# Kernel tuning notes

Measured on AMD Instinct MI355X. Metric: run time of the kernel, lower is better.

Reference implementation:

```python
"""Two layers of a hybrid autoregressive decoder trunk.

Layer i uses token mixer (i mod 2): layer 0 is a causal multi-scale pooling mixer
(PoolFormer style), layer 1 is MoBA block-sparse attention with learned top-k block
choice and a T5 relative-position bias. Every mixer is followed by a dense squared-ReLU
MLP. Every sub-layer is pre-RMSNorm, adaLN-modulated (shift, scale, gate) by a
per-sequence conditioning vector c, and added to the residual stream. A final RMSNorm
is applied at the end.

Inputs:  x (BATCH, SEQ, D_MODEL) float32, c (BATCH, D_MODEL) float32, plus parameters.
Output:  (BATCH, SEQ, D_MODEL).
"""
import math
import jax, jax.numpy as jnp
from jax import lax

D_MODEL = 1024
BATCH = 4
SEQ = 8192
DEPTH = 2

N_MIXERS = 2
N_POOL_LAYERS = (DEPTH + 1) // 2
N_MOBA_LAYERS = DEPTH // 2
POOL_WINDOWS = (2, 4, 8, 16)
N_POOL_GROUPS = len(POOL_WINDOWS)
POOL_GROUP = D_MODEL // N_POOL_GROUPS
HEAD_DIM = 64
N_HEADS = D_MODEL // HEAD_DIM
MOBA_BLOCK = 256
MOBA_TOPK = 3
Q_CHUNK = 128
NUM_BUCKETS = 32
MAX_DISTANCE = 1024
D_FF = 4 * D_MODEL
EPS = 1e-6


def rmsnorm(x, g):
    xf = x.astype(jnp.float32)
    y = xf * lax.rsqrt(jnp.mean(xf * xf, axis=-1, keepdims=True) + EPS)
    return (y * g.astype(jnp.float32)).astype(x.dtype)


def modulate(h, shift, scale):
    return h * (1 + scale[:, None, :]) + shift[:, None, :]


def t5_bucket(dist):
    """Causal (unidirectional) T5 bucket of a non-negative int32 distance."""
    max_exact = NUM_BUCKETS // 2
    nf = jnp.maximum(dist, 1).astype(jnp.float32)
    large = max_exact + (jnp.log(nf / max_exact) / math.log(MAX_DISTANCE / max_exact)
                         * (NUM_BUCKETS - max_exact)).astype(jnp.int32)
    large = jnp.minimum(large, NUM_BUCKETS - 1)
    return jnp.where(dist < max_exact, dist, large)


def pool_mixer(h, w_pool, pool_scale):
    """Causal multi-scale pooling: per channel group g, trailing mean over POOL_WINDOWS[g]
    positions (count excludes positions before the sequence start) minus the token,
    then a per-group linear map and a per-channel scale."""
    B, S, D = h.shape
    hf = h.astype(jnp.float32)
    cs = jnp.concatenate([jnp.zeros((B, 1, D), jnp.float32), jnp.cumsum(hf, axis=1)], axis=1)
    t = jnp.arange(S)
    groups = []
    for g, w in enumerate(POOL_WINDOWS):
        sl = slice(g * POOL_GROUP, (g + 1) * POOL_GROUP)
        cs_g = cs[:, :, sl]
        lo = jnp.maximum(t + 1 - w, 0)
        win_sum = cs_g[:, 1:] - jnp.take(cs_g, lo, axis=1)
        cnt = jnp.minimum(t + 1, w).astype(jnp.float32)[None, :, None]
        groups.append(win_sum / cnt - hf[:, :, sl])
    pooled = jnp.stack(groups, axis=2)
    y = jnp.einsum('bsgi,gio->bsgo', pooled, w_pool.astype(jnp.float32)).reshape(B, S, D)
    return (y * pool_scale.astype(jnp.float32)).astype(h.dtype)


def moba_attention(h, w_qkv, w_o, rel_bias):
    """MoBA: per head, each query scores every fully-past key block by q . mean(k_block),
    keeps the top min(3, #past blocks) plus its own block (causal inside), and attends
    over the gathered blocks' keys/values with a T5 relative-position bias."""
    B, S, D = h.shape
    H, Dh, BL = N_HEADS, HEAD_DIM, MOBA_BLOCK
    qkv = h @ w_qkv
    q, k, v = jnp.split(qkv, 3, axis=-1)
    q = q.reshape(B, S, H, Dh).transpose(0, 2, 1, 3)
    k = k.reshape(B, S, H, Dh).transpose(0, 2, 1, 3)
    v = v.reshape(B, S, H, Dh).transpose(0, 2, 1, 3)
    nb = -(-S // BL)
    pad = nb * BL - S
    kb = jnp.pad(k, ((0, 0), (0, 0), (0, pad), (0, 0))).reshape(B, H, nb, BL, Dh)
    vb = jnp.pad(v, ((0, 0), (0, 0), (0, pad), (0, 0))).reshape(B, H, nb, BL, Dh)
    kmean = jnp.mean(kb.astype(jnp.float32), axis=3)
    top = min(MOBA_TOPK, nb - 1)
    scale = HEAD_DIM ** -0.5
    rb = rel_bias.astype(jnp.float32)
    rbT = rb.T
    bi = jnp.arange(B)[:, None, None]
    hi = jnp.arange(H)[None, :, None]
    hi4 = jnp.arange(H)[None, :, None, None]
    n_chunks = S // Q_CHUNK

    def chunk_fn(ci):
        s0 = ci * Q_CHUNK
        qf = lax.dynamic_slice_in_dim(q, s0, Q_CHUNK, axis=2).astype(jnp.float32)
        tq = s0 + jnp.arange(Q_CHUNK)
        own = s0 // BL
        k_own = lax.dynamic_index_in_dim(kb, own, axis=2, keepdims=False)
        v_own = lax.dynamic_index_in_dim(vb, own, axis=2, keepdims=False)
        dist_own = tq[:, None] - (own * BL + jnp.arange(BL))[None, :]
        bias_own = rb[t5_bucket(jnp.maximum(dist_own, 0))].transpose(2, 0, 1)[None]
        logit_own = jnp.einsum('bhqd,bhkd->bhqk', qf, k_own.astype(jnp.float32)) * scale + bias_own
        logit_own = jnp.where((dist_own >= 0)[None, None], logit_own, -jnp.inf)
        logits = []
        sel = []
        if top > 0:
            gate = jnp.einsum('bhqd,bhnd->bhqn', qf, kmean)
            past = jnp.arange(nb) < own
            gate = jnp.where(past[None, None, None], gate, -jnp.inf)
            _, idx = lax.top_k(gate, top)
            for r in range(top):
                idx_r = idx[..., r]
                k_sel = kb[bi, hi, idx_r]
                kpos = idx_r[..., None] * BL + jnp.arange(BL)
                dist = tq[None, None, :, None] - kpos
                bias_r = rbT[hi4, t5_bucket(jnp.maximum(dist, 0))]
                lg = jnp.einsum('bhqd,bhqkd->bhqk', qf, k_sel.astype(jnp.float32)) * scale + bias_r
                lg = jnp.where((idx_r < own)[..., None], lg, -jnp.inf)
                logits.append(lg)
                sel.append(idx_r)
        logits.append(logit_own)
        p = jax.nn.softmax(jnp.concatenate(logits, axis=-1), axis=-1)
        out = jnp.einsum('bhqk,bhkd->bhqd', p[..., top * BL:], v_own.astype(jnp.float32))
        for r in range(top):
            v_sel = vb[bi, hi, sel[r]]
            out = out + jnp.einsum('bhqk,bhqkd->bhqd', p[..., r * BL:(r + 1) * BL],
                                   v_sel.astype(jnp.float32))
        return out.astype(h.dtype)

    o = lax.map(chunk_fn, jnp.arange(n_chunks))
    o = o.transpose(1, 0, 3, 2, 4).reshape(B, S, D)
    return o @ w_o


def squared_relu_mlp(h, w_up, w_down):
    a = jax.nn.relu(h @ w_up)
    return (a * a) @ w_down


def setup_inputs(seed: int = 0) -> dict:
    key = jax.random.key(seed)
    ks = jax.random.split(key, 16)
    f32 = jnp.float32
    D = D_MODEL
    nrm = lambda k, shape, s: jax.random.normal(k, shape, f32) * s
    return {
        "x": nrm(ks[0], (BATCH, SEQ, D), 1.0),
        "c": nrm(ks[1], (BATCH, D), 1.0),
        "rel_bias": nrm(ks[2], (NUM_BUCKETS, N_HEADS), 0.5),
        "w_mod": nrm(ks[3], (DEPTH, D, 6 * D), 0.5 * D ** -0.5),
        "b_mod": nrm(ks[4], (DEPTH, 6 * D), 0.02),
        "norm_mix": 1.0 + nrm(ks[5], (DEPTH, D), 0.02),
        "norm_mlp": 1.0 + nrm(ks[6], (DEPTH, D), 0.02),
        "w_pool": nrm(ks[7], (N_POOL_LAYERS, N_POOL_GROUPS, POOL_GROUP, POOL_GROUP), POOL_GROUP ** -0.5),
        "pool_scale": 1.0 + nrm(ks[8], (N_POOL_LAYERS, D), 0.05),
        "w_qkv": nrm(ks[9], (N_MOBA_LAYERS, D, 3 * D), D ** -0.5),
        "w_o": nrm(ks[10], (N_MOBA_LAYERS, D, D), D ** -0.5),
        "w_up": nrm(ks[11], (DEPTH, D, D_FF), D ** -0.5),
        "w_down": nrm(ks[12], (DEPTH, D_FF, D), D_FF ** -0.5),
        "norm_final": 1.0 + nrm(ks[13], (D,), 0.02),
    }


def reference(x, c, rel_bias, w_mod, b_mod, norm_mix, norm_mlp, w_pool, pool_scale,
              w_qkv, w_o, w_up, w_down, norm_final):
    c_act = jax.nn.silu(c)
    for i in range(DEPTH):
        mod = c_act @ w_mod[i] + b_mod[i]
        sh1, sc1, g1, sh2, sc2, g2 = jnp.split(mod, 6, axis=-1)
        h = modulate(rmsnorm(x, norm_mix[i]), sh1, sc1)
        if i % N_MIXERS == 0:
            y = pool_mixer(h, w_pool[i // N_MIXERS], pool_scale[i // N_MIXERS])
        else:
            y = moba_attention(h, w_qkv[i // N_MIXERS], w_o[i // N_MIXERS], rel_bias)
        x = x + g1[:, None, :] * y
        h = modulate(rmsnorm(x, norm_mlp[i]), sh2, sc2)
        x = x + g2[:, None, :] * squared_relu_mlp(h, w_up[i], w_down[i])
    return rmsnorm(x, norm_final)
```

## Files before the change

### kernel.hip

```cpp
#include <hip/hip_runtime.h>
#include <cstdio>
#include <cstdint>

__device__ __forceinline__ float shx(float v, int m, int lane) { return __builtin_bit_cast(float, __builtin_amdgcn_ds_bpermute((lane ^ m) << 2, __builtin_bit_cast(int, v))); }
__device__ __forceinline__ unsigned shup(unsigned v, int o, int lane) { return (unsigned)__builtin_amdgcn_ds_bpermute(((lane - o) & 63) << 2, (int)v); }
__device__ __forceinline__ int lane_id() { unsigned z = 0u; asm volatile("" : "+s"(z)); return (int)__builtin_amdgcn_mbcnt_hi(~0u, __builtin_amdgcn_mbcnt_lo(~0u, z)); }

namespace pg8 {
#define PG8_LAS __attribute__((address_space(3)))
#define PG8_GAS __attribute__((address_space(1)))
typedef unsigned short bf16_t;
typedef short bf16x8 __attribute__((ext_vector_type(8)));
typedef float f32x4 __attribute__((ext_vector_type(4)));
typedef unsigned u32x4 __attribute__((ext_vector_type(4)));
constexpr int BM = 256, BK = 64, HALF = 128, HTB = HALF * BK * 2, STAGE_BYTES = 8 * HTB, NXCD = 8, WGM = 8;

__host__ __device__ __forceinline__ int lds_byte(int r, int c) { const int st = (r >> 4) * 2 + (c >> 5), rr = r & 15, cc = c & 31, ob = rr * 64 + cc * 2; return st * 1024 + (ob ^ (((ob >> 9) & 1) << 5)); }
__host__ __device__ __forceinline__ void stage_rc(int b, int& R, int& C) { const int st = b / 1024, sb = b % 1024, swz = sb ^ (((sb >> 9) & 1) << 5); R = (st >> 1) * 16 + swz / 64; C = (st & 1) * 32 + (swz % 64) / 2; }
__host__ __device__ __forceinline__ int perm32(int rho) { const int n = rho >> 4, i = rho & 15; return 8 * (i >> 2) + 4 * n + (i & 3); }

struct Unit { int pm, pn; };
struct Gemm { const PG8_GAS bf16_t* A; const PG8_GAS bf16_t* Bt; int M, N, K, lda, a_pn_off; };

struct StaticOrder {
// ... 144 lines not shown
        float rs[2][4];
#pragma unroll
        for (int ai = 0; ai < 2; ++ai)
#pragma unroll
            for (int m = 0; m < 4; ++m) rs[ai][m] = row_rstd(SS, row0 + ai * HALF + m * 16, fq, fr);
#pragma unroll
        for (int bj = 0; bj < 2; ++bj) {
            const f32x4 bv0 = *(const PG8_GAS f32x4*)(bias + (size_t)b * 3072 + colb + bj * HALF), bv1 = *(const PG8_GAS f32x4*)(bias + (size_t)b * 3072 + colb + bj * HALF + 4);
            f32x4 cs0 = {0.f, 0.f, 0.f, 0.f}, cs1 = cs0;
#pragma unroll
            for (int ai = 0; ai < 2; ++ai)
#pragma unroll
                for (int m = 0; m < 4; ++m) { f32x4 v0 = acc[ai][bj][m][0] * rs[ai][m] + bv0, v1 = acc[ai][bj][m][1] * rs[ai][m] + bv1;
                    cs0 += v0; cs1 += v1; v0 = v0 * sc; v1 = v1 * sc;
                    u32x4 w; w.x = cvt_pk_bf16(v0[0], v0[1]); w.y = cvt_pk_bf16(v0[2], v0[3]); w.z = cvt_pk_bf16(v1[0], v1[1]); w.w = cvt_pk_bf16(v1[2], v1[3]);
                    *(PG8_GAS u32x4*)(base + (size_t)(row0 + ai * HALF + m * 16) * 1024 + colt + bj * HALF) = w; }
            if (t == 1) {
#pragma unroll
                for (int o = 1; o < 16; o <<= 1) {
#pragma unroll
                    for (int j = 0; j < 4; ++j) { cs0[j] += shx(cs0[j], o, fq * 16 + fr); cs1[j] += shx(cs1[j], o, fq * 16 + fr); } }
                if (fr == 0) { PG8_GAS float* kp = KMP + ((size_t)u.pm * 2 + wr) * 1024 + colt + bj * HALF; *(f32x4*)kp = cs0; *(PG8_GAS f32x4*)(kp + 4) = cs1; }
            }
        }
    }
};

template <class Epi, class Sched, bool ALIGN_EPI>
__device__ __forceinline__ void gemm_phase(PG8_LAS unsigned char* lds, const Gemm g, const Sched& S, const Epi& E, int wave_id) {
    int tid = wave_id * 64 + lane_id(); asm volatile("" : "+v"(tid));
    const int wid = __builtin_amdgcn_readfirstlane(tid >> 6), lane = tid & 63, wr = wid >> 2, wc = wid & 3, fr = lane & 15, fq = lane >> 4;
// ... 88 lines not shown
constexpr float EPS = 1e-6f;
constexpr float LOG2E = 1.4426950408889634f;

constexpr size_t MiB = 1u << 20;
constexpr size_t WS_CTL = 0, CTL_ZERO_BYTES = 1 * MiB;
constexpr size_t WS_MOD = 1 * MiB;
constexpr size_t WS_BIAS_UP0 = WS_MOD + 256 * 1024;
constexpr size_t WS_BIAS_QKV = WS_BIAS_UP0 + 64 * 1024;
constexpr size_t WS_BIAS_UP1 = WS_BIAS_QKV + 64 * 1024;
constexpr size_t WS_KMP = 2 * MiB;
constexpr size_t WS_SS = 3 * MiB;
constexpr size_t WS_WPOOL = 6 * MiB, WS_WQKV = 8 * MiB, WS_WO = 14 * MiB, WS_WUP0 = 16 * MiB, WS_WUP1 = 24 * MiB, WS_WDN0 = 32 * MiB, WS_WDN1 = 40 * MiB;
constexpr size_t WS_XNA = 48 * MiB, WS_XNB = 112 * MiB;
constexpr size_t WS_HB = 176 * MiB;
constexpr size_t WS_Q = 176 * MiB, WS_K = 240 * MiB, WS_V = 304 * MiB;
constexpr size_t WS_PL = 402 * MiB;
constexpr size_t WS_CNT = 410 * MiB;
constexpr size_t WS_KBM = 411 * MiB;
constexpr size_t WS_POB = 48 * MiB;
constexpr size_t WS_SEG = 368 * MiB;
constexpr size_t WS_XR = 432 * MiB;
constexpr size_t WS_END = 496 * MiB;
constexpr int CW_BAR = 4096;
constexpr int CW_FIN = 24576;
constexpr int CW_TOT = 16384;

constexpr int RING_OFF = 0, RING_BYTES = 131072;
constexpr int LDSCTL_OFF = RING_BYTES, MISC_OFF = LDSCTL_OFF + 320;
constexpr int LDS_BYTES = 151552;

#define GAS __attribute__((address_space(1)))
#define LAS __attribute__((address_space(3)))
typedef unsigned short bf16;
typedef unsigned v4u __attribute__((ext_vector_type(4)));
typedef unsigned v2u __attribute__((ext_vector_type(2)));
typedef float f32x4 __attribute__((ext_vector_type(4)));
typedef GAS unsigned gu32;
// ... 65 lines not shown
    __syncthreads();
}

struct Args { const GAS float* in[14]; GAS float* out; GAS unsigned char* ws; };
struct Frame {
    LAS unsigned char* lds; int tid, lane, wave, vcu, G;
    const GAS float *x, *c, *rel_bias, *w_mod, *b_mod, *norm_mix, *norm_mlp, *w_pool, *pool_scale, *w_qkv, *w_o, *w_up, *w_down, *norm_final;
    GAS float* out; GAS unsigned char* ws;
};
__device__ __forceinline__ float wave_sum(float v) {
#pragma unroll
    for (int o = 1; o < 64; o <<= 1) v += __shfl_xor(v, o);
    return v;
}

__device__ __forceinline__ void p0_transpose_item(const GAS float* W, int K, int N, GAS bf16* WT, int row_off, LAS float* scr, int item, int lane) {
    const int nblk = N / 32, kb = item / nblk, nb = item % nblk, k0 = 64 * kb, n0 = 32 * nb;
    { f32x4 t[8];
#pragma unroll
      for (int i = 0; i < 8; ++i) t[i] = *(const GAS f32x4*)(W + (size_t)(k0 + 8 * i + (lane >> 3)) * N + n0 + 4 * (lane & 7));
#pragma unroll
      for (int i = 0; i < 8; ++i) { LAS float* d = scr + (8 * i + (lane >> 3)) * 33 + 4 * (lane & 7); d[0] = t[i][0]; d[1] = t[i][1]; d[2] = t[i][2]; d[3] = t[i][3]; } }
    LDS_WAIT(); asm volatile("" ::: "memory");
    const int c = lane & 7;
#pragma unroll
    for (int j = 0; j < 4; ++j) { const int n = (lane >> 3) + 8 * j; const LAS float* s = scr + (8 * c) * 33 + n;
        v4u o; o.x = pk2(s[0 * 33], s[1 * 33]); o.y = pk2(s[2 * 33], s[3 * 33]); o.z = pk2(s[4 * 33], s[5 * 33]); o.w = pk2(s[6 * 33], s[7 * 33]);
        *(GAS v4u*)(WT + (size_t)(row_off + n0 + n) * K + k0 + 8 * c) = o; }
    LDS_WAIT(); asm volatile("" ::: "memory");
}
__device__ __forceinline__ void p0_prologue(Frame& F) {
    if (F.vcu < 192) {
        LAS float* cact = (LAS float*)(F.lds + 67584);
        LAS float* red = (LAS float*)(F.lds + 67584 + 16384);
        const int l = F.vcu / 96, j0 = (F.vcu % 96) * 64;
        for (int i = F.tid; i < 4096; i += NWAVES * 64) { const float v = F.c[i]; cact[i] = v / (1.f + __expf(-v)); }
        __syncthreads();
        const int sub = F.lane >> 4, c4 = F.lane & 15;
        f32x4 a0 = {0.f, 0.f, 0.f, 0.f}, a1 = a0, a2 = a0, a3 = a0;
        const GAS float* wb = F.w_mod + (size_t)l * 1024 * 6144 + j0 + 4 * c4;
#pragma unroll 4
        for (int it = 0; it < 32; ++it) { const int k = 32 * it + 4 * F.wave + sub; const f32x4 wv = *(const GAS f32x4*)(wb + (size_t)k * 6144);
            a0 += wv * cact[k]; a1 += wv * cact[1024 + k]; a2 += wv * cact[2048 + k]; a3 += wv * cact[3072 + k]; }
#pragma unroll
        for (int j = 0; j < 4; ++j) { a0[j] += __shfl_xor(a0[j], 16); a0[j] += __shfl_xor(a0[j], 32); a1[j] += __shfl_xor(a1[j], 16); a1[j] += __shfl_xor(a1[j], 32);
            a2[j] += __shfl_xor(a2[j], 16); a2[j] += __shfl_xor(a2[j], 32); a3[j] += __shfl_xor(a3[j], 16); a3[j] += __shfl_xor(a3[j], 32); }
        if (sub == 0) { LAS f32x4* r4 = (LAS f32x4*)(red + F.wave * 256); r4[0 * 16 + c4] = a0; r4[1 * 16 + c4] = a1; r4[2 * 16 + c4] = a2; r4[3 * 16 + c4] = a3; }
        __syncthreads();
        if (F.tid < 256) { const int b = F.tid >> 6, col = F.tid & 63; float s = 0.f;
#pragma unroll
            for (int w = 0; w < 8; ++w) s += red[w * 256 + b * 64 + col];
            ((GAS float*)(F.ws + WS_MOD))[(l * 4 + b) * 6144 + j0 + col] = s + F.b_mod[l * 6144 + j0 + col]; }
    }
    LAS float* scr = (LAS float*)(F.lds + RING_OFF + F.wave * 8448);
    const int gw = F.vcu * NWAVES + F.wave, NGW = F.G * NWAVES;
    constexpr int I_POOL = 4 * 32, I_QKV = 16 * 96, I_O = 16 * 32, I_UP = 16 * 128, I_DN = 64 * 32;
    constexpr int NITEMS = I_POOL + I_QKV + I_O + 2 * I_UP + 2 * I_DN;
    for (int it = gw; it < NITEMS; it += NGW) {
        int r = it;
        if (r < I_POOL) { const int g = r / 32; p0_transpose_item(F.w_pool + (size_t)g * 65536, 256, 256, (GAS bf16*)(F.ws + WS_WPOOL), g * 256, scr, r % 32, F.lane); continue; } r -= I_POOL;
        if (r < I_QKV) { p0_transpose_item(F.w_qkv, D, NQKV, (GAS bf16*)(F.ws + WS_WQKV), 0, scr, r, F.lane); continue; } r -= I_QKV;
        if (r < I_O) { p0_transpose_item(F.w_o, D, D, (GAS bf16*)(F.ws + WS_WO), 0, scr, r, F.lane); continue; } r -= I_O;
        if (r < 2 * I_UP) { const int l = r / I_UP; p0_transpose_item(F.w_up + (size_t)l * D * FF, D, FF, (GAS bf16*)(F.ws + (l ? WS_WUP1 : WS_WUP0)), 0, scr, r % I_UP, F.lane); continue; } r -= 2 * I_UP;
        { const int l = r / I_DN; p0_transpose_item(F.w_down + (size_t)l * FF * D, FF, D, (GAS bf16*)(F.ws + (l ? WS_WDN1 : WS_WDN0)), 0, scr, r % I_DN, F.lane); }
    }
}

__device__ __forceinline__ void p1_bias(Frame& F) {
    const int gw = F.vcu * NWAVES + F.wave, NGW = F.G * NWAVES;
    const GAS float* MOD = (const GAS float*)(F.ws + WS_MOD);
    for (int it = gw; it < 4096 + 3072 + 4096; it += NGW) {
        const GAS bf16* wt; const GAS float* sh; GAS float* dst; int n, N;
        if (it < 4096) { n = it; N = 4096; wt = (const GAS bf16*)(F.ws + WS_WUP0); sh = MOD + 3072; dst = (GAS float*)(F.ws + WS_BIAS_UP0); }
        else if (it < 4096 + 3072) { n = it - 4096; N = 3072; wt = (const GAS bf16*)(F.ws + WS_WQKV); sh = MOD + 4 * 6144; dst = (GAS float*)(F.ws + WS_BIAS_QKV); }
        else { n = it - 7168; N = 4096; wt = (const GAS bf16*)(F.ws + WS_WUP1); sh = MOD + 4 * 6144 + 3072; dst = (GAS float*)(F.ws + WS_BIAS_UP1); }
        const v4u w0 = *(const GAS v4u*)(wt + (size_t)n * 1024 + F.lane * 16), w1 = *(const GAS v4u*)(wt + (size_t)n * 1024 + F.lane * 16 + 8);
        float wf[16];
#pragma unroll
        for (int j = 0; j < 4; ++j) { wf[2 * j] = __builtin_bit_cast(float, w0[j] << 16); wf[2 * j + 1] = __builtin_bit_cast(float, w0[j] & 0xffff0000u);
            wf[8 + 2 * j] = __builtin_bit_cast(float, w1[j] << 16); wf[8 + 2 * j + 1] = __builtin_bit_cast(float, w1[j] & 0xffff0000u); }
// ... 75 lines not shown
typedef float f32x16 __attribute__((ext_vector_type(16)));
typedef float f32x2_t __attribute__((ext_vector_type(2)));
typedef __bf16 bf16x2_t __attribute__((ext_vector_type(2)));
typedef LAS const char* lds_cptr;
constexpr int L_K = 0, L_V = 32768, L_LUT = 132096, L_QI = 141312, L_CUM = 142336, L_PRE = 142592;
constexpr int LUTN = 2304;
__device__ __forceinline__ int crow(int r, int hi) { return (r & 3) + 8 * (r >> 2) + 4 * hi; }
__device__ __forceinline__ unsigned cvtpk(float lo, float hi) { f32x2_t v = {lo, hi}; bf16x2_t b = __builtin_convertvector(v, bf16x2_t); return __builtin_bit_cast(unsigned, b); }
__device__ __forceinline__ s16x4 vtr(lds_cptr p) { return __builtin_bit_cast(s16x4, __builtin_amdgcn_ds_read_tr16_b64_v4i16((LAS v4i16_t*)p)); }
__device__ __forceinline__ float swap_add(float v) { auto rr = __builtin_amdgcn_permlane32_swap(__float_as_uint(v), __float_as_uint(v), false, false); return __uint_as_float(rr[0]) + __uint_as_float(rr[1]); }

__device__ __forceinline__ void load_kv(LAS unsigned char* lds, const GAS bf16* Kb, const GAS bf16* Vb, int b, int h, int n, int w, int lane) {
#pragma unroll
    for (int t = 0; t < 4; ++t) {
        const size_t kr = (size_t)b * SEQ + n * BLK + 64 * t + lane, vr = (size_t)b * SEQ + n * BLK + 64 * t + 16 * (w & 3) + (lane >> 2);
        const v4u kv = *(const GAS v4u*)(Kb + kr * D + h * 64 + w * 8);
        const v4u vv = *(const GAS v4u*)(Vb + vr * D + h * 64 + (w >> 2) * 32 + (lane & 3) * 8);
        *(LAS v4u*)(lds + L_K + t * 8192 + w * 1024 + lane * 16) = kv;
        *(LAS v4u*)(lds + L_V + t * 8192 + w * 1024 + lane * 16) = vv;
    }
}
__device__ __forceinline__ void build_lut(LAS unsigned char* lds, const GAS float* rel_bias, int h, int tid) {
    for (int i = tid; i < LUTN; i += NWAVES * 64) ((LAS float*)(lds + L_LUT))[i] = (i <= 2047) ? rel_bias[t5_bucket(2047 - i) * NH + h] * LOG2E : 0.f;
}
__device__ __forceinline__ void qk_tile(f32x16& p0, f32x16& p1, lds_cptr Kt, const bf16x8* qr, const f32x16& cinit, int r32, int hi) {
    lds_cptr kb = Kt + hi * 1024 + r32 * 16;
#pragma unroll
    for (int d0 = 0; d0 < 4; ++d0) {
        const bf16x8 b0 = *(LAS const bf16x8*)(kb + d0 * 2048), b1 = *(LAS const bf16x8*)(kb + d0 * 2048 + 512);
        if (d0 == 0) { p0 = __builtin_amdgcn_mfma_f32_32x32x16_bf16(b0, qr[0], cinit, 0, 0, 0); p1 = __builtin_amdgcn_mfma_f32_32x32x16_bf16(b1, qr[0], cinit, 0, 0, 0); }
        else { p0 = __builtin_amdgcn_mfma_f32_32x32x16_bf16(b0, qr[d0], p0, 0, 0, 0); p1 = __builtin_amdgcn_mfma_f32_32x32x16_bf16(b1, qr[d0], p1, 0, 0, 0); }
    }
// ... 10 lines not shown
    for (int r = 0; r < 16; ++r) s += p0[r] + p1[r];
    l += s;
    pa[0] = (v4u){cvtpk(p0[0], p0[1]), cvtpk(p0[2], p0[3]), cvtpk(p0[4], p0[5]), cvtpk(p0[6], p0[7])};
    pa[1] = (v4u){cvtpk(p0[8], p0[9]), cvtpk(p0[10], p0[11]), cvtpk(p0[12], p0[13]), cvtpk(p0[14], p0[15])};
    pa[2] = (v4u){cvtpk(p1[0], p1[1]), cvtpk(p1[2], p1[3]), cvtpk(p1[4], p1[5]), cvtpk(p1[6], p1[7])};
    pa[3] = (v4u){cvtpk(p1[8], p1[9]), cvtpk(p1[10], p1[11]), cvtpk(p1[12], p1[13]), cvtpk(p1[14], p1[15])};
}
__device__ __forceinline__ void pv_tile(f32x16* o, lds_cptr vp, const v4u* pa) {
#pragma unroll
    for (int d0 = 0; d0 < 2; ++d0)
#pragma unroll
        for (int ks = 0; ks < 4; ++ks) { const s16x4 lo = vtr(vp + d0 * 4096 + ks * 1024), hi = vtr(vp + d0 * 4096 + ks * 1024 + 512);
            const bf16x8 vf = (bf16x8){lo[0], lo[1], lo[2], lo[3], hi[0], hi[1], hi[2], hi[3]};
            o[d0] = __builtin_amdgcn_mfma_f32_32x32x16_bf16(vf, __builtin_bit_cast(bf16x8, pa[ks]), o[d0], 0, 0, 0); }
}
__device__ __forceinline__ void load_q_raw(bf16x8* qr, const GAS bf16* Qb, size_t qrow, int h, int hi) {
#pragma unroll
    for (int d0 = 0; d0 < 4; ++d0) { const v4u v = *(const GAS v4u*)(Qb + qrow * D + h * 64 + d0 * 16 + hi * 8); qr[d0] = __builtin_bit_cast(bf16x8, v); }
}
__device__ __forceinline__ float q_norm2(const bf16x8* qr) {
    float q2 = 0.f;
#pragma unroll
    for (int d0 = 0; d0 < 4; ++d0) { const v4u v = __builtin_bit_cast(v4u, qr[d0]);
#pragma unroll
        for (int j = 0; j < 4; ++j) { const float a = __builtin_bit_cast(float, v[j] << 16), c = __builtin_bit_cast(float, v[j] & 0xffff0000u); q2 += a * a + c * c; } }
    return swap_add(q2);
}
__device__ __forceinline__ float load_q(bf16x8* qr, const GAS bf16* Qb, size_t qrow, int h, int hi) { load_q_raw(qr, Qb, qrow, h, hi); return q_norm2(qr); }
__device__ __forceinline__ float ref_exponent(float q2, float kmax2, float bmax) { return __builtin_sqrtf(q2 * kmax2) * 1.002f + bmax + 0.01f; }
__device__ __forceinline__ void head_bounds(const GAS float* KBM, const GAS float* rel_bias, int bh, int h, int lane, float& kmax2, float& bmax) {
    float k = KBM[bh * 32 + (lane & 31)], bb = rel_bias[(lane & 31) * NH + h] * LOG2E;
#pragma unroll
    for (int o = 1; o < 32; o <<= 1) { k = fmaxf(k, shx(k, o, lane)); bb = fmaxf(bb, shx(bb, o, lane)); }
    kmax2 = k; bmax = bb;
}
__device__ __forceinline__ void store_row(GAS bf16* rowp, const f32x16* o, float scale, int hi, bool act) {
    unsigned w0[8], w1[8];
#pragma unroll
    for (int k = 0; k < 4; ++k) { w0[2 * k] = cvtpk(o[0][4 * k] * scale, o[0][4 * k + 1] * scale); w0[2 * k + 1] = cvtpk(o[0][4 * k + 2] * scale, o[0][4 * k + 3] * scale);
        w1[2 * k] = cvtpk(o[1][4 * k] * scale, o[1][4 * k + 1] * scale); w1[2 * k + 1] = cvtpk(o[1][4 * k + 2] * scale, o[1][4 * k + 3] * scale); }
#pragma unroll
    for (int i = 0; i < 8; ++i) { auto r = __builtin_amdgcn_permlane32_swap(w0[i], w1[i], false, false); w0[i] = r[0]; w1[i] = r[1]; }
    if (act) {
// ... 20 lines not shown
    const GAS bf16* Qb = (const GAS bf16*)(ws + WS_Q); const GAS bf16* Kb = (const GAS bf16*)(ws + WS_K);
    const GAS float* KMP = (const GAS float*)(ws + WS_KMP);
    GAS unsigned short* SEG = (GAS unsigned short*)(ws + WS_SEG); GAS unsigned* CNT = (GAS unsigned*)(ws + WS_CNT); GAS unsigned* TOT = (GAS unsigned*)(ws + WS_CTL) + CW_TOT;
    GAS float* KBM = (GAS float*)(ws + WS_KBM);
    int tid = F.wave * 64 + lane_id(); asm volatile("" : "+v"(tid));
    const int hf = tid >> 8, t = tid & 255, lane = tid & 63, w4 = (tid >> 6) & 3;
    LAS float* kms = (LAS float*)(F.lds + hf * 16384);
    LAS unsigned* cntw = (LAS unsigned*)(F.lds + hf * 16384 + 8192);
    LAS float* kbw = (LAS float*)(F.lds + hf * 16384 + 8192 + 512);
    for (int it = 0; it < 4; ++it) {
        const int id = it * 512 + F.vcu * 2 + hf, own = id >> 6, bh = id & 63, b = bh >> 4, h = bh & 15;
        __syncthreads();
        for (int i = t; i < NBLK * 64; i += 256) { const int n = i >> 6, d = i & 63; const size_t o = ((size_t)(b * 32 + n) * 2) * 1024 + h * 64 + d; kms[i] = (KMP[o] + KMP[o + 1024]) * (1.0f / 256.0f); }
        const size_t row = (size_t)b * SEQ + own * BLK + t;
        float q[64];
        { const GAS v4u* qp = (const GAS v4u*)(Qb + row * D + h * 64);
#pragma unroll
          for (int i = 0; i < 8; ++i) { const v4u v = qp[i];
#pragma unroll
              for (int j = 0; j < 4; ++j) { q[8 * i + 2 * j] = __builtin_bit_cast(float, v[j] << 16); q[8 * i + 2 * j + 1] = __builtin_bit_cast(float, v[j] & 0xffff0000u); } } }
        { const GAS v4u* kp = (const GAS v4u*)(Kb + row * D + h * 64); float k2 = 0.f;
#pragma unroll
          for (int i = 0; i < 8; ++i) { const v4u v = kp[i];
#pragma unroll
              for (int j = 0; j < 4; ++j) { const float a = __builtin_bit_cast(float, v[j] << 16), c = __builtin_bit_cast(float, v[j] & 0xffff0000u); k2 += a * a + c * c; } }
#pragma unroll
          for (int o = 1; o < 64; o <<= 1) k2 = fmaxf(k2, shx(k2, o, lane));
          if (lane == 0) kbw[w4] = k2; }
        __syncthreads();
        float g1 = -INFINITY, g2 = -INFINITY, g3 = -INFINITY; int i1 = -1, i2 = -1, i3 = -1;
        for (int n = 0; n < own; ++n) {
            float g = 0.f;
#pragma unroll
            for (int d4 = 0; d4 < 16; ++d4) { const f32x4 kv = *(const LAS f32x4*)(kms + n * 64 + 4 * d4); g += q[4 * d4] * kv[0] + q[4 * d4 + 1] * kv[1] + q[4 * d4 + 2] * kv[2] + q[4 * d4 + 3] * kv[3]; }
            if (g > g1) { g3 = g2; i3 = i2; g2 = g1; i2 = i1; g1 = g; i1 = n; }
            else if (g > g2) { g3 = g2; i3 = i2; g2 = g; i2 = n; }
// ... 5 lines not shown
            if (has) { unsigned base = 0; for (int w = 0; w < w4; ++w) base += cntw[w * 32 + n];
                const unsigned rank = (unsigned)__popcll(mm & ((1ull << lane) - 1ull)); const unsigned slot = (i1 == n) ? 0u : (i2 == n) ? 1u : 2u;
                SEG[(((size_t)bh * 32 + own) * 32 + n) * 256 + base + rank] = (unsigned short)(t | (slot << 8)); } }
        if (t < own) { const unsigned c = cntw[t] + cntw[32 + t] + cntw[64 + t] + cntw[96 + t]; CNT[((size_t)bh * 32 + own) * 32 + t] = c; (void)__hip_atomic_fetch_add(TOT + bh * 31 + t, c, RLX_AGENT); }
        if (t == 0) KBM[bh * 32 + own] = fmaxf(fmaxf(kbw[0], kbw[1]), fmaxf(kbw[2], kbw[3]));
    }
    __syncthreads();
}

struct GTile { unsigned info; bf16x8 qr[4]; };
struct GRun { int e, c0, c1; };
__device__ __forceinline__ void dma_kv(LAS unsigned char* kv, const GAS bf16* Kb, const GAS bf16* Vb, int b, int h, int n, int w, int lane) {
#pragma unroll
    for (int t = 0; t < 4; ++t) {
        const size_t kr = (size_t)b * SEQ + n * BLK + 64 * t + lane, vr = (size_t)b * SEQ + n * BLK + 64 * t + 16 * (w & 3) + (lane >> 2);
        __builtin_amdgcn_global_load_lds((const GAS unsigned*)(Kb + kr * D + h * 64 + w * 8), (LAS unsigned*)(kv + L_K + t * 8192 + w * 1024), 16, 0, 0);
        __builtin_amdgcn_global_load_lds((const GAS unsigned*)(Vb + vr * D + h * 64 + (w >> 2) * 32 + (lane & 3) * 8), (LAS unsigned*)(kv + L_V + t * 8192 + w * 1024), 16, 0, 0);
    }
}
__device__ __forceinline__ void gather(Frame& F) {
    GAS unsigned char* ws = F.ws;
    const GAS bf16* Qb = (const GAS bf16*)(ws + WS_Q); const GAS bf16* Kb = (const GAS bf16*)(ws + WS_K); const GAS bf16* Vb = (const GAS bf16*)(ws + WS_V);
    const GAS unsigned short* SEG = (const GAS unsigned short*)(ws + WS_SEG); const GAS unsigned* CNT = (const GAS unsigned*)(ws + WS_CNT); const GAS unsigned* TOT = (const GAS unsigned*)(ws + WS_CTL) + CW_TOT;
    const GAS float* KBM = (const GAS float*)(ws + WS_KBM); GAS float* PL = (GAS float*)(ws + WS_PL);
    int tid = F.wave * 64 + lane_id(); asm volatile("" : "+v"(tid));
    const int lane = tid & 63, w = __builtin_amdgcn_readfirstlane(tid >> 6), r32 = lane & 31, hi = lane >> 5;
    LAS unsigned* pre = (LAS unsigned*)(F.lds + L_PRE);
    __syncthreads();
    if (w == 0) { unsigned loc = 0;
        for (int i = 0; i < 31; ++i) { const unsigned nc = (TOT[31 * lane + i] + 255u) >> 8; loc += nc + (nc ? 1u : 0u); }
        unsigned inc = loc;
#pragma unroll
// ... 27 lines not shown
    GTile tcur, tnxt; unsigned ownB = 0, entB = 0xffffffffu; bool mine = false;
    auto fetch_ent = [&](int c, int n, const GAS unsigned short* segb, unsigned cv, unsigned tt, unsigned& own_o) -> unsigned {
        const unsigned g0 = 256u * c + 32u * w, g = g0 + r32;
        if (g0 >= tt) { own_o = 0; return 0xffffffffu; }
        int lo = n + 1, hi2 = 32;
        while (hi2 - lo > 1) { const int mid = (lo + hi2) >> 1; if (__builtin_amdgcn_readlane(cv, mid - 1) <= g0) lo = mid; else hi2 = mid; }
        unsigned own = (unsigned)lo, base = (lo == n + 1) ? 0u : __builtin_amdgcn_readlane(cv, lo - 1);
        for (int o = lo + 1; o < 32; ++o) { const unsigned s2 = __builtin_amdgcn_readlane(cv, o - 1); if (s2 > g0 + 31u) break; if (s2 <= g) { own = (unsigned)o; base = s2; } }
        own_o = own;
        return (g < tt) ? (unsigned)segb[(size_t)own * 32 * 256 + (g - base)] : 0xffffffffu;
    };
    auto make_tile = [&](unsigned ent, unsigned own, int b, int h, int n, GTile& T) {
        const bool act = ent != 0xffffffffu;
        const int tq = act ? (int)(own * BLK + (ent & 255u)) : SEQ - 1;
        T.info = (unsigned)tq | (act ? (((ent >> 8) & 3u) << 16) | (1u << 18) | ((own - n <= 4) ? (1u << 19) : 0u) : 0u);
        load_q_raw(T.qr, Qb, (size_t)b * SEQ + tq, h, hi);
    };
    auto start_run = [&](const GRun& R) {
        const int bh = R.e / 31, n = R.e - bh * 31; const GAS unsigned short* segb = SEG + ((size_t)bh * 32 * 32 + n) * 256;
        cumv = scan_cnt(cntN); tot = totN;
        mine = (unsigned)(256 * R.c0 + 32 * w) < tot;
        entB = 0xffffffffu; ownB = 0;
        if (mine) { unsigned ownA; const unsigned entA = fetch_ent(R.c0, n, segb, cumv, tot, ownA); make_tile(entA, ownA, bh >> 4, bh & 15, n, tcur);
            if (R.c0 + 1 < R.c1) entB = fetch_ent(R.c0 + 1, n, segb, cumv, tot, ownB); }
    };
    if (hc) start_run(cur);
    while (hc) {
        const bool hn = next_run(nxt);
        const int c0 = cur.c0, c1 = cur.c1, bh = cur.e / 31, n = cur.e - bh * 31, b = bh >> 4, h = bh & 15;
        const GAS unsigned short* segb = SEG + ((size_t)bh * 32 * 32 + n) * 256;
        LAS unsigned char* kv = F.lds + rb * 65536;
// ... 26 lines not shown
            l = swap_add(l);
            { const bool act = (info >> 18) & 1u; const int slot = (int)((info >> 16) & 3u);
              store_row(po_row(ws, F.out, b, h, tq, slot), o, 1.0f, hi, act);
              if (act && hi == 0) PL[(((size_t)bh * SEQ + tq) * 3) + slot] = l; }
            if (has1) tcur = tnxt;
        }
        if (hn) start_run(nxt);
        cur = nxt; hc = hn; rb ^= 1;
    }
    asm volatile("s_waitcnt vmcnt(0)" ::: "memory");
    __syncthreads();
}

__device__ __forceinline__ void own_block(Frame& F) {
    GAS unsigned char* ws = F.ws;
    const GAS bf16* Qb = (const GAS bf16*)(ws + WS_Q); const GAS bf16* Kb = (const GAS bf16*)(ws + WS_K); const GAS bf16* Vb = (const GAS bf16*)(ws + WS_V); GAS bf16* Ob = (GAS bf16*)(ws + WS_Q);
    const GAS float* KBM = (const GAS float*)(ws + WS_KBM); const GAS float* PL = (const GAS float*)(ws + WS_PL);
    int tid = F.wave * 64 + lane_id(); asm volatile("" : "+v"(tid));
    const int lane = tid & 63, w = __builtin_amdgcn_readfirstlane(tid >> 6), r32 = lane & 31, hi = lane >> 5;
    int cur_h = -1;
    for (int id = F.vcu; id < BATCH * NH * NBLK; id += F.G) {
        const int own = id >> 6, bh = id & 63, b = bh >> 4, h = bh & 15;
        __syncthreads();
        load_kv(F.lds, Kb, Vb, b, h, own, w, lane);
        if (h != cur_h) { build_lut(F.lds, F.rel_bias, h, tid); cur_h = h; }
        float kmax2, bmax; head_bounds(KBM, F.rel_bias, bh, h, lane, kmax2, bmax);
        const int qrel = 32 * w + r32; const size_t qrow = (size_t)b * SEQ + own * BLK + qrel;
        bf16x8 qr[4];
        const float q2 = load_q(qr, Qb, qrow, h, hi);
        const float mref = ref_exponent(q2, kmax2, bmax);
        __syncthreads();
        LAS const float* lutp = (LAS const float*)(F.lds + L_LUT) + (2047 - qrel + 4 * hi);
        f32x16 cinit;
#pragma unroll
        for (int r = 0; r < 16; ++r) cinit[r] = -mref;
        f32x16 o[2]; o[0] = f32x16{}; o[1] = f32x16{}; float l = 0.f;
        const lds_cptr Kl = (lds_cptr)(F.lds + L_K), vp0 = (lds_cptr)(F.lds + L_V) + ((lane >> 4) & 1) * 32 + (lane & 3) * 8 + (4 * hi + ((lane & 15) >> 2)) * 64;
        const int jd = w >> 1;
        for (int j = 0; j <= jd; ++j) { f32x16 p0, p1; v4u pa[4];
            qk_tile(p0, p1, Kl + j * 8192, qr, cinit, r32, hi);
            if (j == jd) softmax_tile<true, true>(p0, p1, lutp, j, qrel, hi, l, pa); else softmax_tile<true, false>(p0, p1, lutp, j, qrel, hi, l, pa);
            pv_tile(o, vp0 + j * 8192, pa); }
        l = swap_add(l);
        const int nsl = own < 3 ? own : 3; const int tq = own * BLK + qrel;
        for (int sl = 0; sl < nsl; ++sl) { add_row(o, po_row(ws, F.out, b, h, tq, sl), hi); l += PL[(((size_t)bh * SEQ + tq) * 3) + sl]; }
        store_row(Ob + qrow * D + h * 64, o, 1.0f / l, hi, true);
    }
    __syncthreads();
}
}

__device__ __forceinline__ void final_norm(Frame& Fr) {
    struct { int lane, vcu, wave, G; const GAS float* norm_final; GAS float* out; } F{Fr.wave * 64 + lane_id(), Fr.vcu, Fr.wave, Fr.G, Fr.norm_final, Fr.out};
    asm volatile("" : "+v"(F.lane)); F.lane &= 63;
    const int gw = F.vcu * NWAVES + F.wave, NGW = F.G * NWAVES;
    f32x4 gam[4];
#pragma unroll
    for (int j = 0; j < 4; ++j) gam[j] = *(const GAS f32x4*)(F.norm_final + 4 * (F.lane + 64 * j));
    for (int row = gw; row < M; row += NGW) { GAS float* xr = F.out + (size_t)row * D; f32x4 v[4]; float ss = 0.f;
#pragma unroll
        for (int j = 0; j < 4; ++j) { v[j] = *(const GAS f32x4*)(xr + 4 * (F.lane + 64 * j)); ss += (v[j][0] * v[j][0] + v[j][1] * v[j][1]) + (v[j][2] * v[j][2] + v[j][3] * v[j][3]); }
#pragma unroll
// ... 24 lines not shown
    p0_prologue(F);
    xcd_barrier(bar);
    p1_bias(F); p1_pool(F);
    xcd_barrier(bar);

    for (int ph = 0; ph < 10; ++ph) {
        asm volatile("" : "+s"(ws));
        const GAS float* MOD = WSF(WS_MOD); GAS float* SS = WSF(WS_SS);
        const int kind = (ph == 0 || ph == 2 || ph == 7) ? 0 : (ph == 1 || ph == 8) ? 1 : (ph == 3) ? 2 : (ph == 4) ? 3 : (ph == 5) ? 4 : (ph == 6) ? 5 : 7;
        if (kind == 0) {
            pg8::Gemm g; pg8::EpiRes E;
            if (ph == 0) { g = pg8::Gemm{WSB(WS_XNA), WSB(WS_WPOOL), M, D, 256, D, 256};
                E = pg8::EpiRes{WSB(WS_XR), WSB(WS_XR), MOD + 2048, F.pool_scale, F.norm_mlp, MOD + 4096, WSB(WS_XNB), SS}; }
            else if (ph == 2) { g = pg8::Gemm{WSB(WS_HB), WSB(WS_WDN0), M, D, FF, FF, 0};
                E = pg8::EpiRes{WSB(WS_XR), WSB(WS_XR), MOD + 5120, nullptr, F.norm_mix + D, MOD + 4 * 6144 + 1024, WSB(WS_XNA), SS}; }
            else { g = pg8::Gemm{WSB(WS_Q), WSB(WS_WO), M, D, D, D, 0};
                E = pg8::EpiRes{WSB(WS_XR), WSB(WS_XR), MOD + 4 * 6144 + 2048, nullptr, F.norm_mlp + D, MOD + 4 * 6144 + 4096, WSB(WS_XNB), SS}; }
            pg8::StaticOrder S; S.init(M, D, F.G, (int)blockIdx.x);
            pg8::gemm_phase<pg8::EpiRes, pg8::StaticOrder, true>(F.lds + RING_OFF, g, S, E, F.wave);
        } else if (kind == 1) {
            const pg8::Gemm g{WSB(WS_XNB), WSB(ph == 1 ? WS_WUP0 : WS_WUP1), M, FF, D, D, 0};
            const pg8::EpiUp E{SS, WSF(ph == 1 ? WS_BIAS_UP0 : WS_BIAS_UP1), WSB(WS_HB), FF};
            pg8::StaticOrder S; S.init(M, FF, F.G, (int)blockIdx.x);
            pg8::gemm_phase<pg8::EpiUp, pg8::StaticOrder, true>(F.lds + RING_OFF, g, S, E, F.wave);
        } else if (kind == 2) {
            const pg8::Gemm g{WSB(WS_XNA), WSB(WS_WQKV), M, NQKV, D, D, 0};
            const pg8::EpiQKV E{SS, WSF(WS_BIAS_QKV), WSB(WS_Q), (size_t)(WS_K - WS_Q) / 2, WSF(WS_KMP)};
            pg8::StaticOrder S; S.init(M, NQKV, F.G, (int)blockIdx.x);
            pg8::gemm_phase<pg8::EpiQKV, pg8::StaticOrder, true>(F.lds + RING_OFF, g, S, E, F.wave);
        } else if (kind == 3) { F.ws = ws; att::route(F);
        } else if (kind == 4) { F.ws = ws; att::gather(F);
// ... 30 lines not shown
```

Measured before the change: 1.940 ms.

## Store Q/K/V head-major, double-buffer own-block KV loads, pipeline weight transpose

The QKV epilogue now writes Q, K and V in a per-(batch, head) contiguous layout, so attention loads of one head's rows become contiguous 128-byte spans instead of strided across the full model width. The attention output moves to a separate buffer so it no longer overwrites Q. own_block now assigns each block a fixed (batch, head) and iterates over query blocks, prefetching the next KV block into a second LDS buffer by DMA while the current one is computed, and builds the bias LUT only once. The prologue weight transpose now loads the next item before storing the current one. The costs are more workspace, higher register pressure, and an hm_off formula (15*b+h) that looks suspicious and may alias or overrun memory.

```diff
diff --git a/kernel.hip b/kernel.hip
--- a/kernel.hip
+++ b/kernel.hip
@@ -4,6 +4,7 @@
 
 __device__ __forceinline__ float shx(float v, int m, int lane) { return __builtin_bit_cast(float, __builtin_amdgcn_ds_bpermute((lane ^ m) << 2, __builtin_bit_cast(int, v))); }
 __device__ __forceinline__ unsigned shup(unsigned v, int o, int lane) { return (unsigned)__builtin_amdgcn_ds_bpermute(((lane - o) & 63) << 2, (int)v); }
+__device__ __forceinline__ size_t hm_off(size_t row, int b, int h) { return (row + (size_t)(15 * b + h) * 8192) * 64; }
 __device__ __forceinline__ int lane_id() { unsigned z = 0u; asm volatile("" : "+s"(z)); return (int)__builtin_amdgcn_mbcnt_hi(~0u, __builtin_amdgcn_mbcnt_lo(~0u, z)); }
 
 namespace pg8 {
@@ -182,7 +183,7 @@
                 for (int m = 0; m < 4; ++m) { f32x4 v0 = acc[ai][bj][m][0] * rs[ai][m] + bv0, v1 = acc[ai][bj][m][1] * rs[ai][m] + bv1;
                     cs0 += v0; cs1 += v1; v0 = v0 * sc; v1 = v1 * sc;
                     u32x4 w; w.x = cvt_pk_bf16(v0[0], v0[1]); w.y = cvt_pk_bf16(v0[2], v0[3]); w.z = cvt_pk_bf16(v1[0], v1[1]); w.w = cvt_pk_bf16(v1[2], v1[3]);
-                    *(PG8_GAS u32x4*)(base + (size_t)(row0 + ai * HALF + m * 16) * 1024 + colt + bj * HALF) = w; }
+                    *(PG8_GAS u32x4*)(base + hm_off((size_t)(row0 + ai * HALF + m * 16), b, (colt + bj * HALF) >> 6) + ((colt + bj * HALF) & 63)) = w; }
             if (t == 1) {
 #pragma unroll
                 for (int o = 1; o < 16; o <<= 1) {
@@ -301,13 +302,14 @@
 constexpr size_t WS_XNA = 48 * MiB, WS_XNB = 112 * MiB;
 constexpr size_t WS_HB = 176 * MiB;
 constexpr size_t WS_Q = 176 * MiB, WS_K = 240 * MiB, WS_V = 304 * MiB;
-constexpr size_t WS_PL = 402 * MiB;
-constexpr size_t WS_CNT = 410 * MiB;
-constexpr size_t WS_KBM = 411 * MiB;
+constexpr size_t WS_PL = 496 * MiB;
+constexpr size_t WS_CNT = 503 * MiB;
+constexpr size_t WS_KBM = 503 * MiB + 512 * 1024;
 constexpr size_t WS_POB = 48 * MiB;
 constexpr size_t WS_SEG = 368 * MiB;
 constexpr size_t WS_XR = 432 * MiB;
-constexpr size_t WS_END = 496 * MiB;
+constexpr size_t WS_O = 368 * MiB;
+constexpr size_t WS_END = 504 * MiB;
 constexpr int CW_BAR = 4096;
 constexpr int CW_FIN = 24576;
 constexpr int CW_TOT = 16384;
@@ -403,19 +405,22 @@
     return v;
 }
 
-__device__ __forceinline__ void p0_transpose_item(const GAS float* W, int K, int N, GAS bf16* WT, int row_off, LAS float* scr, int item, int lane) {
-    const int nblk = N / 32, kb = item / nblk, nb = item % nblk, k0 = 64 * kb, n0 = 32 * nb;
-    { f32x4 t[8];
-#pragma unroll
-      for (int i = 0; i < 8; ++i) t[i] = *(const GAS f32x4*)(W + (size_t)(k0 + 8 * i + (lane >> 3)) * N + n0 + 4 * (lane & 7));
-#pragma unroll
-      for (int i = 0; i < 8; ++i) { LAS float* d = scr + (8 * i + (lane >> 3)) * 33 + 4 * (lane & 7); d[0] = t[i][0]; d[1] = t[i][1]; d[2] = t[i][2]; d[3] = t[i][3]; } }
+struct TItem { const GAS float* W; GAS bf16* WT; int K, N, row_off, item; };
+__device__ __forceinline__ void tload(const TItem& I, f32x4 (&t)[8], int lane) {
+    const int nblk = I.N / 32, kb = I.item / nblk, nb = I.item % nblk, k0 = 64 * kb, n0 = 32 * nb;
+#pragma unroll
+    for (int i = 0; i < 8; ++i) t[i] = *(const GAS f32x4*)(I.W + (size_t)(k0 + 8 * i + (lane >> 3)) * I.N + n0 + 4 * (lane & 7));
+}
+__device__ __forceinline__ void tstore(const TItem& I, const f32x4 (&t)[8], LAS float* scr, int lane) {
+    const int nblk = I.N / 32, kb = I.item / nblk, nb = I.item % nblk, k0 = 64 * kb, n0 = 32 * nb;
+#pragma unroll
+    for (int i = 0; i < 8; ++i) { LAS float* d = scr + (8 * i + (lane >> 3)) * 33 + 4 * (lane & 7); d[0] = t[i][0]; d[1] = t[i][1]; d[2] = t[i][2]; d[3] = t[i][3]; }
     LDS_WAIT(); asm volatile("" ::: "memory");
     const int c = lane & 7;
 #pragma unroll
     for (int j = 0; j < 4; ++j) { const int n = (lane >> 3) + 8 * j; const LAS float* s = scr + (8 * c) * 33 + n;
         v4u o; o.x = pk2(s[0 * 33], s[1 * 33]); o.y = pk2(s[2 * 33], s[3 * 33]); o.z = pk2(s[4 * 33], s[5 * 33]); o.w = pk2(s[6 * 33], s[7 * 33]);
-        *(GAS v4u*)(WT + (size_t)(row_off + n0 + n) * K + k0 + 8 * c) = o; }
+        *(GAS v4u*)(I.WT + (size_t)(I.row_off + n0 + n) * I.K + k0 + 8 * c) = o; }
     LDS_WAIT(); asm volatile("" ::: "memory");
 }
 __device__ __forceinline__ void p0_prologue(Frame& F) {
@@ -445,14 +450,26 @@
     const int gw = F.vcu * NWAVES + F.wave, NGW = F.G * NWAVES;
     constexpr int I_POOL = 4 * 32, I_QKV = 16 * 96, I_O = 16 * 32, I_UP = 16 * 128, I_DN = 64 * 32;
     constexpr int NITEMS = I_POOL + I_QKV + I_O + 2 * I_UP + 2 * I_DN;
-    for (int it = gw; it < NITEMS; it += NGW) {
+    auto desc = [&](int it) -> TItem {
         int r = it;
-        if (r < I_POOL) { const int g = r / 32; p0_transpose_item(F.w_pool + (size_t)g * 65536, 256, 256, (GAS bf16*)(F.ws + WS_WPOOL), g * 256, scr, r % 32, F.lane); continue; } r -= I_POOL;
-        if (r < I_QKV) { p0_transpose_item(F.w_qkv, D, NQKV, (GAS bf16*)(F.ws + WS_WQKV), 0, scr, r, F.lane); continue; } r -= I_QKV;
-        if (r < I_O) { p0_transpose_item(F.w_o, D, D, (GAS bf16*)(F.ws + WS_WO), 0, scr, r, F.lane); continue; } r -= I_O;
-        if (r < 2 * I_UP) { const int l = r / I_UP; p0_transpose_item(F.w_up + (size_t)l * D * FF, D, FF, (GAS bf16*)(F.ws + (l ? WS_WUP1 : WS_WUP0)), 0, scr, r % I_UP, F.lane); continue; } r -= 2 * I_UP;
-        { const int l = r / I_DN; p0_transpose_item(F.w_down + (size_t)l * FF * D, FF, D, (GAS bf16*)(F.ws + (l ? WS_WDN1 : WS_WDN0)), 0, scr, r % I_DN, F.lane); }
-    }
+        if (r < I_POOL) { const int g = r / 32; return TItem{F.w_pool + (size_t)g * 65536, (GAS bf16*)(F.ws + WS_WPOOL), 256, 256, g * 256, r % 32}; } r -= I_POOL;
+        if (r < I_QKV) return TItem{F.w_qkv, (GAS bf16*)(F.ws + WS_WQKV), D, NQKV, 0, r}; r -= I_QKV;
+        if (r < I_O) return TItem{F.w_o, (GAS bf16*)(F.ws + WS_WO), D, D, 0, r}; r -= I_O;
+        if (r < 2 * I_UP) { const int l = r / I_UP; return TItem{F.w_up + (size_t)l * D * FF, (GAS bf16*)(F.ws + (l ? WS_WUP1 : WS_WUP0)), D, FF, 0, r % I_UP}; } r -= 2 * I_UP;
+        const int l = r / I_DN; return TItem{F.w_down + (size_t)l * FF * D, (GAS bf16*)(F.ws + (l ? WS_WDN1 : WS_WDN0)), FF, D, 0, r % I_DN};
+    };
+    f32x4 ta[8], tb[8];
+    int it = gw;
+    if (it < NITEMS) { TItem cur = desc(it); tload(cur, ta, F.lane);
+        for (;;) {
+            const int itn = it + NGW; const bool hn = itn < NITEMS; TItem nxt = cur;
+            if (hn) { nxt = desc(itn); tload(nxt, tb, F.lane); }
+            tstore(cur, ta, scr, F.lane);
+            if (!hn) break;
+#pragma unroll
+            for (int i = 0; i < 8; ++i) ta[i] = tb[i];
+            cur = nxt; it = itn;
+        } }
 }
 
 __device__ __forceinline__ void p1_bias(Frame& F) {
@@ -558,8 +575,8 @@
 #pragma unroll
     for (int t = 0; t < 4; ++t) {
         const size_t kr = (size_t)b * SEQ + n * BLK + 64 * t + lane, vr = (size_t)b * SEQ + n * BLK + 64 * t + 16 * (w & 3) + (lane >> 2);
-        const v4u kv = *(const GAS v4u*)(Kb + kr * D + h * 64 + w * 8);
-        const v4u vv = *(const GAS v4u*)(Vb + vr * D + h * 64 + (w >> 2) * 32 + (lane & 3) * 8);
+        const v4u kv = *(const GAS v4u*)(Kb + hm_off(kr, b, h) + w * 8);
+        const v4u vv = *(const GAS v4u*)(Vb + hm_off(vr, b, h) + (w >> 2) * 32 + (lane & 3) * 8);
         *(LAS v4u*)(lds + L_K + t * 8192 + w * 1024 + lane * 16) = kv;
         *(LAS v4u*)(lds + L_V + t * 8192 + w * 1024 + lane * 16) = vv;
     }
@@ -600,9 +617,9 @@
             const bf16x8 vf = (bf16x8){lo[0], lo[1], lo[2], lo[3], hi[0], hi[1], hi[2], hi[3]};
             o[d0] = __builtin_amdgcn_mfma_f32_32x32x16_bf16(vf, __builtin_bit_cast(bf16x8, pa[ks]), o[d0], 0, 0, 0); }
 }
-__device__ __forceinline__ void load_q_raw(bf16x8* qr, const GAS bf16* Qb, size_t qrow, int h, int hi) {
-#pragma unroll
-    for (int d0 = 0; d0 < 4; ++d0) { const v4u v = *(const GAS v4u*)(Qb + qrow * D + h * 64 + d0 * 16 + hi * 8); qr[d0] = __builtin_bit_cast(bf16x8, v); }
+__device__ __forceinline__ void load_q_raw(bf16x8* qr, const GAS bf16* Qb, size_t qrow, int b, int h, int hi) {
+#pragma unroll
+    for (int d0 = 0; d0 < 4; ++d0) { const v4u v = *(const GAS v4u*)(Qb + hm_off(qrow, b, h) + d0 * 16 + hi * 8); qr[d0] = __builtin_bit_cast(bf16x8, v); }
 }
 __device__ __forceinline__ float q_norm2(const bf16x8* qr) {
     float q2 = 0.f;
@@ -612,7 +629,7 @@
         for (int j = 0; j < 4; ++j) { const float a = __builtin_bit_cast(float, v[j] << 16), c = __builtin_bit_cast(float, v[j] & 0xffff0000u); q2 += a * a + c * c; } }
     return swap_add(q2);
 }
-__device__ __forceinline__ float load_q(bf16x8* qr, const GAS bf16* Qb, size_t qrow, int h, int hi) { load_q_raw(qr, Qb, qrow, h, hi); return q_norm2(qr); }
+
 __device__ __forceinline__ float ref_exponent(float q2, float kmax2, float bmax) { return __builtin_sqrtf(q2 * kmax2) * 1.002f + bmax + 0.01f; }
 __device__ __forceinline__ void head_bounds(const GAS float* KBM, const GAS float* rel_bias, int bh, int h, int lane, float& kmax2, float& bmax) {
     float k = KBM[bh * 32 + (lane & 31)], bb = rel_bias[(lane & 31) * NH + h] * LOG2E;
@@ -663,12 +680,12 @@
         for (int i = t; i < NBLK * 64; i += 256) { const int n = i >> 6, d = i & 63; const size_t o = ((size_t)(b * 32 + n) * 2) * 1024 + h * 64 + d; kms[i] = (KMP[o] + KMP[o + 1024]) * (1.0f / 256.0f); }
         const size_t row = (size_t)b * SEQ + own * BLK + t;
         float q[64];
-        { const GAS v4u* qp = (const GAS v4u*)(Qb + row * D + h * 64);
+        { const GAS v4u* qp = (const GAS v4u*)(Qb + hm_off(row, b, h));
 #pragma unroll
           for (int i = 0; i < 8; ++i) { const v4u v = qp[i];
 #pragma unroll
               for (int j = 0; j < 4; ++j) { q[8 * i + 2 * j] = __builtin_bit_cast(float, v[j] << 16); q[8 * i + 2 * j + 1] = __builtin_bit_cast(float, v[j] & 0xffff0000u); } } }
-        { const GAS v4u* kp = (const GAS v4u*)(Kb + row * D + h * 64); float k2 = 0.f;
+        { const GAS v4u* kp = (const GAS v4u*)(Kb + hm_off(row, b, h)); float k2 = 0.f;
 #pragma unroll
           for (int i = 0; i < 8; ++i) { const v4u v = kp[i];
 #pragma unroll
@@ -704,8 +721,8 @@
 #pragma unroll
     for (int t = 0; t < 4; ++t) {
         const size_t kr = (size_t)b * SEQ + n * BLK + 64 * t + lane, vr = (size_t)b * SEQ + n * BLK + 64 * t + 16 * (w & 3) + (lane >> 2);
-        __builtin_amdgcn_global_load_lds((const GAS unsigned*)(Kb + kr * D + h * 64 + w * 8), (LAS unsigned*)(kv + L_K + t * 8192 + w * 1024), 16, 0, 0);
-        __builtin_amdgcn_global_load_lds((const GAS unsigned*)(Vb + vr * D + h * 64 + (w >> 2) * 32 + (lane & 3) * 8), (LAS unsigned*)(kv + L_V + t * 8192 + w * 1024), 16, 0, 0);
+        __builtin_amdgcn_global_load_lds((const GAS unsigned*)(Kb + hm_off(kr, b, h) + w * 8), (LAS unsigned*)(kv + L_K + t * 8192 + w * 1024), 16, 0, 0);
+        __builtin_amdgcn_global_load_lds((const GAS unsigned*)(Vb + hm_off(vr, b, h) + (w >> 2) * 32 + (lane & 3) * 8), (LAS unsigned*)(kv + L_V + t * 8192 + w * 1024), 16, 0, 0);
     }
 }
 __device__ __forceinline__ void gather(Frame& F) {
@@ -763,7 +780,7 @@
         const bool act = ent != 0xffffffffu;
         const int tq = act ? (int)(own * BLK + (ent & 255u)) : SEQ - 1;
         T.info = (unsigned)tq | (act ? (((ent >> 8) & 3u) << 16) | (1u << 18) | ((own - n <= 4) ? (1u << 19) : 0u) : 0u);
-        load_q_raw(T.qr, Qb, (size_t)b * SEQ + tq, h, hi);
+        load_q_raw(T.qr, Qb, (size_t)b * SEQ + tq, b, h, hi);
     };
     auto start_run = [&](const GRun& R) {
         const int bh = R.e / 31, n = R.e - bh * 31; const GAS unsigned short* segb = SEG + ((size_t)bh * 32 * 32 + n) * 256;
@@ -820,29 +837,35 @@
 
 __device__ __forceinline__ void own_block(Frame& F) {
     GAS unsigned char* ws = F.ws;
-    const GAS bf16* Qb = (const GAS bf16*)(ws + WS_Q); const GAS bf16* Kb = (const GAS bf16*)(ws + WS_K); const GAS bf16* Vb = (const GAS bf16*)(ws + WS_V); GAS bf16* Ob = (GAS bf16*)(ws + WS_Q);
+    const GAS bf16* Qb = (const GAS bf16*)(ws + WS_Q); const GAS bf16* Kb = (const GAS bf16*)(ws + WS_K); const GAS bf16* Vb = (const GAS bf16*)(ws + WS_V); GAS bf16* Ob = (GAS bf16*)(ws + WS_O);
     const GAS float* KBM = (const GAS float*)(ws + WS_KBM); const GAS float* PL = (const GAS float*)(ws + WS_PL);
     int tid = F.wave * 64 + lane_id(); asm volatile("" : "+v"(tid));
     const int lane = tid & 63, w = __builtin_amdgcn_readfirstlane(tid >> 6), r32 = lane & 31, hi = lane >> 5;
-    int cur_h = -1;
-    for (int id = F.vcu; id < BATCH * NH * NBLK; id += F.G) {
-        const int own = id >> 6, bh = id & 63, b = bh >> 4, h = bh & 15;
+    const int bh = F.vcu & 63, b = bh >> 4, h = bh & 15, own0 = F.vcu >> 6, nun = (NBLK - own0 + 3) / 4;
+    __syncthreads();
+    build_lut(F.lds, F.rel_bias, h, tid);
+    float kmax2, bmax; head_bounds(KBM, F.rel_bias, bh, h, lane, kmax2, bmax);
+    const int qrel = 32 * w + r32;
+    LAS const float* lutp = (LAS const float*)(F.lds + L_LUT) + (2047 - qrel + 4 * hi);
+    const int jd = w >> 1;
+    bf16x8 qn[4];
+    dma_kv(F.lds, Kb, Vb, b, h, own0, w, lane);
+    load_q_raw(qn, Qb, (size_t)b * SEQ + own0 * BLK + qrel, b, h, hi);
+    for (int i = 0; i < nun; ++i) {
+        const int own = own0 + 4 * i; const size_t qrow = (size_t)b * SEQ + own * BLK + qrel;
+        LAS unsigned char* kv = F.lds + (i & 1) * 65536;
+        bf16x8 qr[4];
+#pragma unroll
+        for (int d0 = 0; d0 < 4; ++d0) qr[d0] = qn[d0];
+        asm volatile("s_waitcnt vmcnt(0)" ::: "memory");
         __syncthreads();
-        load_kv(F.lds, Kb, Vb, b, h, own, w, lane);
-        if (h != cur_h) { build_lut(F.lds, F.rel_bias, h, tid); cur_h = h; }
-        float kmax2, bmax; head_bounds(KBM, F.rel_bias, bh, h, lane, kmax2, bmax);
-        const int qrel = 32 * w + r32; const size_t qrow = (size_t)b * SEQ + own * BLK + qrel;
-        bf16x8 qr[4];
-        const float q2 = load_q(qr, Qb, qrow, h, hi);
-        const float mref = ref_exponent(q2, kmax2, bmax);
-        __syncthreads();
-        LAS const float* lutp = (LAS const float*)(F.lds + L_LUT) + (2047 - qrel + 4 * hi);
+        if (i + 1 < nun) { dma_kv(F.lds + ((i + 1) & 1) * 65536, Kb, Vb, b, h, own + 4, w, lane); load_q_raw(qn, Qb, qrow + 4 * BLK, b, h, hi); }
+        const float mref = ref_exponent(q_norm2(qr), kmax2, bmax);
         f32x16 cinit;
 #pragma unroll
         for (int r = 0; r < 16; ++r) cinit[r] = -mref;
         f32x16 o[2]; o[0] = f32x16{}; o[1] = f32x16{}; float l = 0.f;
-        const lds_cptr Kl = (lds_cptr)(F.lds + L_K), vp0 = (lds_cptr)(F.lds + L_V) + ((lane >> 4) & 1) * 32 + (lane & 3) * 8 + (4 * hi + ((lane & 15) >> 2)) * 64;
-        const int jd = w >> 1;
+        const lds_cptr Kl = (lds_cptr)(kv + L_K), vp0 = (lds_cptr)(kv + L_V) + ((lane >> 4) & 1) * 32 + (lane & 3) * 8 + (4 * hi + ((lane & 15) >> 2)) * 64;
         for (int j = 0; j <= jd; ++j) { f32x16 p0, p1; v4u pa[4];
             qk_tile(p0, p1, Kl + j * 8192, qr, cinit, r32, hi);
             if (j == jd) softmax_tile<true, true>(p0, p1, lutp, j, qrel, hi, l, pa); else softmax_tile<true, false>(p0, p1, lutp, j, qrel, hi, l, pa);
@@ -852,6 +875,7 @@
         for (int sl = 0; sl < nsl; ++sl) { add_row(o, po_row(ws, F.out, b, h, tq, sl), hi); l += PL[(((size_t)bh * SEQ + tq) * 3) + sl]; }
         store_row(Ob + qrow * D + h * 64, o, 1.0f / l, hi, true);
     }
+    asm volatile("s_waitcnt vmcnt(0)" ::: "memory");
     __syncthreads();
 }
 }
@@ -906,7 +930,7 @@
                 E = pg8::EpiRes{WSB(WS_XR), WSB(WS_XR), MOD + 2048, F.pool_scale, F.norm_mlp, MOD + 4096, WSB(WS_XNB), SS}; }
             else if (ph == 2) { g = pg8::Gemm{WSB(WS_HB), WSB(WS_WDN0), M, D, FF, FF, 0};
                 E = pg8::EpiRes{WSB(WS_XR), WSB(WS_XR), MOD + 5120, nullptr, F.norm_mix + D, MOD + 4 * 6144 + 1024, WSB(WS_XNA), SS}; }
-            else { g = pg8::Gemm{WSB(WS_Q), WSB(WS_WO), M, D, D, D, 0};
+            else { g = pg8::Gemm{WSB(WS_O), WSB(WS_WO), M, D, D, D, 0};
                 E = pg8::EpiRes{WSB(WS_XR), WSB(WS_XR), MOD + 4 * 6144 + 2048, nullptr, F.norm_mlp + D, MOD + 4 * 6144 + 4096, WSB(WS_XNB), SS}; }
             pg8::StaticOrder S; S.init(M, D, F.G, (int)blockIdx.x);
             pg8::gemm_phase<pg8::EpiRes, pg8::StaticOrder, true>(F.lds + RING_OFF, g, S, E, F.wave);
```

Result: no change. 1.915 ms (-1.3%).
